# Kernel optimization log

Hardware: AMD Instinct MI355X
Metric: run time of the kernel (lower is better)

The kernel has to match this reference:

```python
import math
import jax, jax.numpy as jnp
from jax import lax
import numpy as np

D_MODEL = 1024
BATCH = 16
SEQ = 2048
DEPTH = 1

D_RNN = 1344
LRU_BLOCKS = 4
LRU_BLOCK_W = D_RNN // LRU_BLOCKS
CONV_W = 4
LRU_C = 8.0
N_HEADS = 16
HEAD_DIM = 64
N_KV_GROUPS = 4
HEADS_PER_GROUP = N_HEADS // N_KV_GROUPS
CMP_BLOCK = 32
CMP_STRIDE = 16
SEL_BLOCK = 64
N_SELECT = 16
WINDOW = 512
PHI_HIDDEN = 256
Q_BLOCK = 32
SEL_FORCED = 1e4
NEG_INF = -1e30
REL_BUCKETS = 32
REL_MAX_DIST = 128
D_FF = 4 * D_MODEL
NORM_EPS = 1e-6

Q_W = N_HEADS * HEAD_DIM
KV_W = N_KV_GROUPS * HEAD_DIM
SPLIT_SIZES = (D_RNN, D_RNN, Q_W, KV_W, KV_W, KV_W, KV_W, KV_W, KV_W, 3 * N_HEADS, D_MODEL, D_MODEL)
D_IN = 2 * D_RNN + Q_W + 6 * KV_W + 3 * N_HEADS + 2 * D_MODEL


def rmsnorm(x, g):
    xf = x.astype(jnp.float32)
    y = xf * lax.rsqrt(jnp.mean(xf * xf, axis=-1, keepdims=True) + NORM_EPS)
    return y.astype(x.dtype) * g


def t5_bucket(dist):
    max_exact = REL_BUCKETS // 2
    d = jnp.maximum(dist, 0)
    df = jnp.maximum(d.astype(jnp.float32), 1.0)
    large = max_exact + (jnp.log(df / max_exact) / math.log(REL_MAX_DIST / max_exact)
                         * (REL_BUCKETS - max_exact)).astype(jnp.int32)
    large = jnp.minimum(large, REL_BUCKETS - 1)
    return jnp.where(d < max_exact, d, large)


def masked_softmax(s, mask):
    p = jax.nn.softmax(jnp.where(mask, s.astype(jnp.float32), NEG_INF), axis=-1)
    return jnp.where(mask, p, 0.0)


def causal_depthwise_conv(x, w, b):
    y = lax.conv_general_dilated(x, w[:, None, :], window_strides=(1,), padding=[(CONV_W - 1, 0)],
                                 dimension_numbers=("NWC", "WIO", "NWC"),
                                 feature_group_count=x.shape[-1])
    return y + b


def block_diag_linear(x, w, b):
    xb = x.reshape(x.shape[0], x.shape[1], LRU_BLOCKS, LRU_BLOCK_W)
    y = jnp.einsum("btni,nij->btnj", xb, w) + b
    return y.reshape(x.shape)


def rg_lru(x, w_a, b_a, w_x, b_x, lam):
    r = jax.nn.sigmoid(block_diag_linear(x, w_a, b_a)).astype(jnp.float32)
    i = jax.nn.sigmoid(block_diag_linear(x, w_x, b_x))
    log_a = -LRU_C * r * jax.nn.softplus(-lam.astype(jnp.float32))
    a = jnp.exp(log_a)
    mult = jnp.sqrt(-jnp.expm1(2.0 * log_a))
    first = (jnp.arange(x.shape[1]) == 0)[None, :, None]
    mult = jnp.where(first, 1.0, mult)
    u = mult * (i * x).astype(jnp.float32)

    def combine(c1, c2):
        a1, b1 = c1
        a2, b2 = c2
        return a1 * a2, a2 * b1 + b2

    _, h = lax.associative_scan(combine, (a, u), axis=1)
    return h.astype(x.dtype)


def compress_blocks(z, pe, w1, w2):
    b, t = z.shape[0], z.shape[1]
    n_c = (t - CMP_BLOCK) // CMP_STRIDE + 1
    idx = jnp.arange(n_c)[:, None] * CMP_STRIDE + jnp.arange(CMP_BLOCK)[None, :]
    blk = z[:, idx] + pe[None, None, :, None, :]
    flat = blk.transpose(0, 3, 1, 2, 4).reshape(b, N_KV_GROUPS, n_c, CMP_BLOCK * HEAD_DIM)
    return jax.nn.gelu(flat @ w1, approximate=True) @ w2


def nsa_mixer(q, k_c, v_c, k_s, v_s, k_w, v_w, g_nsa, rel_bias,
              phi_k_pe, phi_k_w1, phi_k_w2, phi_v_pe, phi_v_w1, phi_v_w2,
              q_norm, kc_norm, ks_norm, kw_norm):
    B, T, _ = q.shape
    G, R, hd = N_KV_GROUPS, HEADS_PER_GROUP, HEAD_DIM
    qh = rmsnorm(q.reshape(B, T, N_HEADS, hd), q_norm) * (hd ** -0.5)
    qh = qh.reshape(B, T, G, R, hd).transpose(0, 2, 3, 1, 4)
    kv = lambda z: z.reshape(B, T, G, hd)
    kc = rmsnorm(compress_blocks(kv(k_c), phi_k_pe, phi_k_w1, phi_k_w2), kc_norm)
    vc = compress_blocks(kv(v_c), phi_v_pe, phi_v_w1, phi_v_w2)
    n_c = kc.shape[2]
    n_sblk = T // SEL_BLOCK
    ks = rmsnorm(kv(k_s), ks_norm).transpose(0, 2, 1, 3).reshape(B, G, n_sblk, SEL_BLOCK, hd)
    vs = kv(v_s).transpose(0, 2, 1, 3).reshape(B, G, n_sblk, SEL_BLOCK, hd)
    pad = ((0, 0), (0, 0), (WINDOW, 0), (0, 0))
    kw = jnp.pad(rmsnorm(kv(k_w), kw_norm).transpose(0, 2, 1, 3), pad)
    vw = jnp.pad(kv(v_w).transpose(0, 2, 1, 3), pad)
    gates = jax.nn.sigmoid(g_nsa.reshape(B, T, G, R, 3).transpose(0, 2, 3, 1, 4))
    bias_gr = rel_bias.T.reshape(G, R, REL_BUCKETS)

    cstart = jnp.arange(n_c) * CMP_STRIDE
    cend = cstart + CMP_BLOCK - 1
    sj = jnp.arange(n_sblk)
    cover = ((cstart[:, None] < (sj[None, :] + 1) * SEL_BLOCK)
             & (cend[:, None] >= sj[None, :] * SEL_BLOCK)).astype(jnp.float32)
    n_top = min(N_SELECT, n_sblk)
    L = n_top * SEL_BLOCK
    bi = jnp.arange(B)[:, None, None, None]
    gi = jnp.arange(G)[None, :, None, None]
    gi5 = jnp.arange(G)[None, :, None, None, None]
    ri5 = jnp.arange(R)[None, None, :, None, None]

    def attend_block(blk):
        t0 = blk * Q_BLOCK
        tq = t0 + jnp.arange(Q_BLOCK)
        qb = lax.dynamic_slice_in_dim(qh, t0, Q_BLOCK, axis=3)
        gb = lax.dynamic_slice_in_dim(gates, t0, Q_BLOCK, axis=3)
        s_c = (jnp.einsum("bgrqd,bgcd->bgrqc", qb, kc).astype(jnp.float32)
               + bias_gr[:, :, t5_bucket(tq[:, None] - cend[None, :])])
        p_c = masked_softmax(s_c, cend[None, :] <= tq[:, None])
        o_c = jnp.einsum("bgrqc,bgcd->bgrqd", p_c.astype(vc.dtype), vc)
        imp = jnp.einsum("bgrqc,cj->bgqj", p_c, cover)
        qblk = tq // SEL_BLOCK
        causal_j = sj[None, :] <= qblk[:, None]
        forced = causal_j & ((sj[None, :] == 0) | (sj[None, :] >= qblk[:, None] - 1))
        score = jnp.where(forced, SEL_FORCED, jnp.where(causal_j, imp, -1.0))
        top_v, top_i = lax.top_k(score, n_top)
        k_sel = ks[bi, gi, top_i].reshape(B, G, Q_BLOCK, L, hd)
        v_sel = vs[bi, gi, top_i].reshape(B, G, Q_BLOCK, L, hd)
        pos = top_i[..., None] * SEL_BLOCK + jnp.arange(SEL_BLOCK)
        mask_s = ((top_v >= 0.0)[..., None] & (pos <= tq[:, None, None])).reshape(B, G, Q_BLOCK, L)
        dist_s = tq[:, None] - pos.reshape(B, G, Q_BLOCK, L)
        s_s = (jnp.einsum("bgrqd,bgqld->bgrql", qb, k_sel).astype(jnp.float32)
               + bias_gr[gi5, ri5, t5_bucket(dist_s)[:, :, None]])
        p_s = masked_softmax(s_s, mask_s[:, :, None])
        o_s = jnp.einsum("bgrql,bgqld->bgrqd", p_s.astype(v_sel.dtype), v_sel)
        kwb = lax.dynamic_slice_in_dim(kw, t0, WINDOW + Q_BLOCK, axis=2)
        vwb = lax.dynamic_slice_in_dim(vw, t0, WINDOW + Q_BLOCK, axis=2)
        sk = t0 - WINDOW + jnp.arange(WINDOW + Q_BLOCK)
        dist_w = tq[:, None] - sk[None, :]
        mask_w = (dist_w >= 0) & (dist_w < WINDOW) & (sk[None, :] >= 0)
        s_w = (jnp.einsum("bgrqd,bgsd->bgrqs", qb, kwb).astype(jnp.float32)
               + bias_gr[:, :, t5_bucket(dist_w)])
        p_w = masked_softmax(s_w, mask_w)
        o_w = jnp.einsum("bgrqs,bgsd->bgrqd", p_w.astype(vwb.dtype), vwb)
        return gb[..., 0:1] * o_c + gb[..., 1:2] * o_s + gb[..., 2:3] * o_w

    o = lax.map(attend_block, jnp.arange(T // Q_BLOCK))
    return o.transpose(1, 0, 4, 2, 3, 5).reshape(B, T, Q_W)


def hybrid_layer(x, rel_bias, norm_mix, w_in, conv_w, conv_b, gate_a_w, gate_a_b, gate_x_w, gate_x_b,
                 lru_lambda, phi_k_pe, phi_k_w1, phi_k_w2, phi_v_pe, phi_v_w1, phi_v_w2,
                 q_norm, kc_norm, ks_norm, kw_norm, proj_a, proj_b, w_out,
                 norm_mlp, w_mlp_in, w_mlp_out):
    xn = rmsnorm(x, norm_mix)
    cuts = [int(c) for c in np.cumsum(SPLIT_SIZES)[:-1]]
    (u_rnn, u_gate, q, k_c, v_c, k_s, v_s, k_w, v_w, g_nsa, g_a, g_b) = jnp.split(xn @ w_in, cuts, axis=-1)
    h_a = rg_lru(causal_depthwise_conv(u_rnn, conv_w, conv_b), gate_a_w, gate_a_b, gate_x_w, gate_x_b, lru_lambda)
    y_a = h_a * jax.nn.gelu(u_gate, approximate=True)
    y_b = nsa_mixer(q, k_c, v_c, k_s, v_s, k_w, v_w, g_nsa, rel_bias,
                    phi_k_pe, phi_k_w1, phi_k_w2, phi_v_pe, phi_v_w1, phi_v_w2,
                    q_norm, kc_norm, ks_norm, kw_norm)
    merged = jax.nn.sigmoid(g_a) * (y_a @ proj_a) + jax.nn.sigmoid(g_b) * (y_b @ proj_b)
    h = x + merged @ w_out
    z = rmsnorm(h, norm_mlp) @ w_mlp_in
    return h + jnp.square(jax.nn.relu(z)) @ w_mlp_out


def setup_inputs(seed: int = 0) -> dict:
    key = jax.random.key(seed)
    ks = jax.random.split(key, 32)
    nrm = lambda k, shape, scale: jax.random.normal(k, shape, jnp.float32) * scale
    gain = lambda k, shape: 1.0 + 0.05 * jax.random.normal(k, shape, jnp.float32)
    a0 = jax.random.uniform(ks[9], (DEPTH, D_RNN), jnp.float32, minval=0.9, maxval=0.999)
    s = a0 ** (1.0 / LRU_C)
    lam = jnp.log(s) - jnp.log1p(-s)
    cw = CMP_BLOCK * HEAD_DIM
    return {
        "x": nrm(ks[0], (BATCH, SEQ, D_MODEL), 1.0),
        "norm_mix": gain(ks[1], (DEPTH, D_MODEL)),
        "w_in": nrm(ks[2], (DEPTH, D_MODEL, D_IN), D_MODEL ** -0.5),
        "conv_w": nrm(ks[3], (DEPTH, CONV_W, D_RNN), CONV_W ** -0.5),
        "conv_b": nrm(ks[4], (DEPTH, D_RNN), 0.1),
        "gate_a_w": nrm(ks[5], (DEPTH, LRU_BLOCKS, LRU_BLOCK_W, LRU_BLOCK_W), LRU_BLOCK_W ** -0.5),
        "gate_a_b": nrm(ks[6], (DEPTH, LRU_BLOCKS, LRU_BLOCK_W), 0.1),
        "gate_x_w": nrm(ks[7], (DEPTH, LRU_BLOCKS, LRU_BLOCK_W, LRU_BLOCK_W), LRU_BLOCK_W ** -0.5),
        "gate_x_b": nrm(ks[8], (DEPTH, LRU_BLOCKS, LRU_BLOCK_W), 0.1),
        "lru_lambda": lam,
        "phi_k_pe": nrm(ks[10], (DEPTH, CMP_BLOCK, HEAD_DIM), 0.1),
        "phi_k_w1": nrm(ks[11], (DEPTH, cw, PHI_HIDDEN), cw ** -0.5),
        "phi_k_w2": nrm(ks[12], (DEPTH, PHI_HIDDEN, HEAD_DIM), PHI_HIDDEN ** -0.5),
        "phi_v_pe": nrm(ks[13], (DEPTH, CMP_BLOCK, HEAD_DIM), 0.1),
        "phi_v_w1": nrm(ks[14], (DEPTH, cw, PHI_HIDDEN), cw ** -0.5),
        "phi_v_w2": nrm(ks[15], (DEPTH, PHI_HIDDEN, HEAD_DIM), PHI_HIDDEN ** -0.5),
        "q_norm": gain(ks[16], (DEPTH, HEAD_DIM)),
        "kc_norm": gain(ks[17], (DEPTH, HEAD_DIM)),
        "ks_norm": gain(ks[18], (DEPTH, HEAD_DIM)),
        "kw_norm": gain(ks[19], (DEPTH, HEAD_DIM)),
        "rel_bias": nrm(ks[20], (REL_BUCKETS, N_HEADS), 0.5),
        "proj_a": nrm(ks[21], (DEPTH, D_RNN, D_MODEL), D_RNN ** -0.5),
        "proj_b": nrm(ks[22], (DEPTH, Q_W, D_MODEL), Q_W ** -0.5),
        "w_out": nrm(ks[23], (DEPTH, D_MODEL, D_MODEL), D_MODEL ** -0.5),
        "norm_mlp": gain(ks[24], (DEPTH, D_MODEL)),
        "w_mlp_in": nrm(ks[25], (DEPTH, D_MODEL, D_FF), D_MODEL ** -0.5),
        "w_mlp_out": nrm(ks[26], (DEPTH, D_FF, D_MODEL), D_FF ** -0.5),
# ... rest of the reference not shown
```

## Files before the change

### kernel.hip

```cpp
#include <hip/hip_runtime.h>
#include <hip/hip_cooperative_groups.h>
#include <cstdio>
#include <cstdint>
#ifndef FASTMASK
#define FASTMASK 0xFFFFFFFFu
#endif
#define FAST(p) ((FASTMASK >> (p)) & 1u)
namespace cg = cooperative_groups;

typedef unsigned short bf16_t;
constexpr int NTHREADS = 512;
constexpr int LDS_BYTES = 163840;
constexpr size_t MiB = 1u << 20;

constexpr int NB = 16, T = 2048, D = 1024, M = NB * T;
constexpr int DRNN = 1344, BW = 336, QW = 1024, KVW = 256, NH = 16, HD = 64, NG = 4;
constexpr int DIN = 7344, DFF = 4096, NC = 127, NSB = 32, CROWS = NB * NG * NC;
constexpr int C_URNN = 0, C_UGATE = 1344, C_Q = 2688, C_KV = 3712, C_GN = 5248, C_GA = 5296, C_GB = 6320;
constexpr float EPS = 1e-6f, LOG2E = 1.4426950408889634f;
constexpr int YA_LD = 1408, XC_LD = 384;

constexpr size_t WS_RSTD = 1 * MiB, WS_RSTD2 = 1 * MiB + 512 * 1024, WS_KCC = 2 * MiB, WS_VCC = 4 * MiB, WS_SEL = 6 * MiB;
constexpr size_t WS_URNN = 52 * MiB, WS_UGATE = 136 * MiB, WS_Q = 220 * MiB, WS_KV = 284 * MiB  , WS_GN = 380 * MiB, WS_GA = 384 * MiB, WS_GB = 448 * MiB, WS_END = 512 * MiB;
constexpr size_t WS_PES = 1 * MiB + 448 * 1024  , WS_NORMS = 1 * MiB + 384 * 1024, WS_LAMC = 1 * MiB + 256 * 1024, WS_SSQ = 6 * MiB + 512 * 1024  ;
// ... 204 lines not shown
            PG8_LDA(At, 0, 1); PG8_STAGE(PG8_SA(0, 0), a2, voffA);
            PG8_BAR; PG8_WAIT_L(0); PG8_MMA(1, 0, At, B0); PG8_BAR; PG8_SCHED;
            PG8_STAGE(PG8_SB(0, 1), b2 + hstep, voffB);
            PG8_WAIT_V(6); PG8_BAR; PG8_MMA(1, 1, At, B1); PG8_BAR;
            PG8_LDB(B0, 1, 0); PG8_SCHED; PG8_LDA(At, 1, 0); PG8_STAGE(PG8_SA(0, 1), a2 + hstep, voffA);
            PG8_WAIT_L(8); PG8_BAR; PG8_WAIT_L(0); PG8_MMA(0, 0, At, B0); PG8_BAR; PG8_SCHED;
            PG8_LDB(B1, 1, 1); PG8_STAGE(PG8_SB(1, 0), b3, voffB);
            PG8_BAR; PG8_WAIT_L(0); PG8_MMA(0, 1, At, B1); PG8_BAR;
            PG8_LDA(At, 1, 1); PG8_STAGE(PG8_SA(1, 0), a3, voffA);
            PG8_BAR; PG8_WAIT_L(0); PG8_MMA(1, 0, At, B0); PG8_BAR; PG8_SCHED;
            PG8_STAGE(PG8_SB(1, 1), b3 + hstep, voffB);
            PG8_WAIT_V(6); PG8_BAR; PG8_MMA(1, 1, At, B1); PG8_BAR;
            }
        }
        if constexpr (ALIGN_EPI) { if (wr == 0) PG8_BAR; }
        if constexpr (!Epi::AFTER_DRAIN) { E(acc, cur, wr, wc, fr, fq); S.done(cur); }
        if (!has_next) break;
#pragma unroll
        for (int a = 0; a < 2; ++a)
#pragma unroll
            for (int b = 0; b < 2; ++b)
#pragma unroll
                for (int m = 0; m < 4; ++m)
#pragma unroll
                    for (int n = 0; n < 2; ++n) acc[a][b][m][n] = (f32x4){0.f, 0.f, 0.f, 0.f};
        cur = nxt; cA = nA; cB = nB; ++ui;
        if constexpr (ALIGN_EPI) { if (wr == 1) PG8_BAR; }
    }
    PG8_WAIT_V(0);
    if constexpr (!ALIGN_EPI) { if (wr == 0) PG8_BAR; }
    PG8_BAR;
    if constexpr (Epi::AFTER_DRAIN) { E.fused(acc, cur, wr, wc, fr, fq, lds, wid, lane); S.done(cur); }
#undef PG8_SA
#undef PG8_SB
#undef PG8_STAGE
#undef PG8_LDA
#undef PG8_LDB
#undef PG8_MMA
#undef PG8_WAIT_V
#undef PG8_WAIT_L
#undef PG8_BAR
#undef PG8_SCHED
}
}

namespace pg8 {
__device__ __forceinline__ float sigm(float x) { return __builtin_amdgcn_rcpf(1.f + __expf(-x)); }
__device__ __forceinline__ float gelu_t(float x) { const float u = 1.5957691216057308f * (x + 0.044715f * x * x * x); return x * __builtin_amdgcn_rcpf(1.f + __expf(-u)); }
__device__ __forceinline__ u32x4 pack8(const f32x4& a, const f32x4& b) { u32x4 w; w.x = cvt_pk_bf16(a[0], a[1]); w.y = cvt_pk_bf16(a[2], a[3]); w.z = cvt_pk_bf16(b[0], b[1]); w.w = cvt_pk_bf16(b[2], b[3]); return w; }
__device__ __forceinline__ void unpack8(const u32x4& w, f32x4& a, f32x4& b) {
    a[0] = __uint_as_float(w.x << 16); a[1] = __uint_as_float(w.x & 0xffff0000u); a[2] = __uint_as_float(w.y << 16); a[3] = __uint_as_float(w.y & 0xffff0000u);
    b[0] = __uint_as_float(w.z << 16); b[1] = __uint_as_float(w.z & 0xffff0000u); b[2] = __uint_as_float(w.w << 16); b[3] = __uint_as_float(w.w & 0xffff0000u); }

struct Ep1F {
    static constexpr bool PERM = true, AFTER_DRAIN = false;
    bf16_t *urnn, *ugate, *q, *kv, *gn, *ga; const PG8_LAS float* norms; bf16_t* flat; const PG8_LAS float* pes;
    __device__ __forceinline__ void operator()(const f32x4 (&acc)[2][2][4][2], const Unit& u, int wr, int wc, int fr, int fq) const {
        const int row0 = u.pm * BM + wr * 64 + fr, pn = u.pn;
        if (pn == 4 || pn == 5) {
            const PG8_LAS float* pe = pes + (pn - 4) * 2048; bf16_t* fl = flat + (size_t)(pn - 4) * 8192 * 2048;
#pragma unroll
            for (int ai = 0; ai < 2; ++ai)
#pragma unroll
                for (int m = 0; m < 4; ++m) { const int mt = row0 + ai * HALF + m * 16, b = mt >> 11, t = mt & (T - 1), c1 = t >> 4, l1 = t & 15; const size_t rb = (size_t)((b * 4 + wc) * NC + c1) * 2048;
#pragma unroll
                    for (int bj = 0; bj < 2; ++bj) { const int d0 = 32 * bj + 8 * fq; const f32x4 v0 = acc[ai][bj][m][0], v1 = acc[ai][bj][m][1];
                        if (c1 < NC) { const PG8_LAS float* p = pe + l1 * 64 + d0; *(u32x4*)(fl + rb + l1 * 64 + d0) = pack8(v0 + *(const PG8_LAS f32x4*)p, v1 + *(const PG8_LAS f32x4*)(p + 4)); }
                        if (c1 > 0) { const PG8_LAS float* p = pe + (l1 + 16) * 64 + d0; *(u32x4*)(fl + rb - 2048 + (l1 + 16) * 64 + d0) = pack8(v0 + *(const PG8_LAS f32x4*)p, v1 + *(const PG8_LAS f32x4*)(p + 4)); } } }
            return;
        }
        if (pn < 10) {
            const bool donorm = pn < 4 || pn == 6 || pn == 8; const PG8_LAS float* g = norms + (pn < 4 ? 0 : (pn == 6 ? 64 : 128)); const float sc = pn < 4 ? 0.125f * LOG2E : 1.f;
            bf16_t* base; int ld;
            if (pn < 4) { base = q + 256 * pn + 64 * wc + 8 * fq; ld = QW; } else { base = kv + (size_t)(pn - 4) * ((size_t)M * KVW) + 64 * wc + 8 * fq; ld = KVW; }
            f32x4 gv[2][2];
#pragma unroll
            for (int bj = 0; bj < 2; ++bj)
#pragma unroll
                for (int n = 0; n < 2; ++n) gv[bj][n] = donorm ? *(const PG8_LAS f32x4*)(g + 32 * bj + 8 * fq + 4 * n) : (f32x4){1.f, 1.f, 1.f, 1.f};
#pragma unroll
            for (int ai = 0; ai < 2; ++ai)
#pragma unroll
                for (int m = 0; m < 4; ++m) {
                    float ss = 0.f;
#pragma unroll
                    for (int bj = 0; bj < 2; ++bj)
#pragma unroll
                        for (int n = 0; n < 2; ++n) { const f32x4 v = acc[ai][bj][m][n]; ss += (v[0] * v[0] + v[1] * v[1]) + (v[2] * v[2] + v[3] * v[3]); }
                    ss += __shfl_xor(ss, 16); ss += __shfl_xor(ss, 32);
                    const float r = donorm ? rsqrtf(ss * (1.f / 64.f) + EPS) * sc : 1.f;
                    bf16_t* rowp = base + (size_t)(row0 + ai * HALF + m * 16) * ld;
#pragma unroll
                    for (int bj = 0; bj < 2; ++bj) *(u32x4*)(rowp + 32 * bj) = pack8(acc[ai][bj][m][0] * r * gv[bj][0], acc[ai][bj][m][1] * r * gv[bj][1]);
                }
        } else if (pn < 18) {
            bf16_t* base = ga + (pn < 14 ? (size_t)0 : (size_t)M * D) + 256 * ((pn - 10) & 3) + 32 * wc + 8 * fq;
#pragma unroll
            for (int ai = 0; ai < 2; ++ai)
#pragma unroll
                for (int m = 0; m < 4; ++m) { bf16_t* rowp = base + (size_t)(row0 + ai * HALF + m * 16) * D;
#pragma unroll
                    for (int bj = 0; bj < 2; ++bj) { f32x4 v0 = acc[ai][bj][m][0], v1 = acc[ai][bj][m][1];
#pragma unroll
                        for (int e = 0; e < 4; ++e) { v0[e] = sigm(v0[e]); v1[e] = sigm(v1[e]); }
                        *(u32x4*)(rowp + bj * HALF) = pack8(v0, v1); } }
        } else { seg3<0>(acc, pn, row0, wc, fq); seg3<1>(acc, pn, row0, wc, fq); }
// ... 110 lines not shown
                    *(u32x4*)(o + off + bj * HALF) = pack8(acc[ai][bj][m][0] * g0, acc[ai][bj][m][1] * g1); } }
    }
};
struct EpMergedF {
    static constexpr bool PERM = true, AFTER_DRAIN = false;
    const bf16_t* g; const bf16_t* t1; bf16_t* o;
    __device__ __forceinline__ void operator()(const f32x4 (&acc)[2][2][4][2], const Unit& u, int wr, int wc, int fr, int fq) const {
        const int row0 = u.pm * BM + wr * 64 + fr, col0 = u.pn * BM + wc * 32 + 8 * fq;
#pragma unroll
        for (int ai = 0; ai < 2; ++ai) {
            u32x4 gv[4][2], tv[4][2];
#pragma unroll
            for (int m = 0; m < 4; ++m) { const size_t off = (size_t)(row0 + ai * HALF + m * 16) * D + col0;
#pragma unroll
                for (int bj = 0; bj < 2; ++bj) { gv[m][bj] = *(const u32x4*)(g + off + bj * HALF); tv[m][bj] = *(const u32x4*)(t1 + off + bj * HALF); } }
#pragma unroll
            for (int m = 0; m < 4; ++m) { const size_t off = (size_t)(row0 + ai * HALF + m * 16) * D + col0;
#pragma unroll
                for (int bj = 0; bj < 2; ++bj) { f32x4 g0, g1, t0, t1v; unpack8(gv[m][bj], g0, g1); unpack8(tv[m][bj], t0, t1v);
                    *(u32x4*)(o + off + bj * HALF) = pack8(t0 + acc[ai][bj][m][0] * g0, t1v + acc[ai][bj][m][1] * g1); } }
            asm volatile("" ::: "memory");
        }
    }
};
struct EpHF {
    static constexpr bool PERM = true, AFTER_DRAIN = false;
    const float* x; float* h; bf16_t* hb; float* ssq;
    __device__ __forceinline__ void operator()(const f32x4 (&acc)[2][2][4][2], const Unit& u, int wr, int wc, int fr, int fq) const {
        const int row0 = u.pm * BM + wr * 64 + fr, col0 = u.pn * BM + wc * 32 + 8 * fq;
#pragma unroll
        for (int ai = 0; ai < 2; ++ai) {
            f32x4 xv[4][2][2];
#pragma unroll
            for (int m = 0; m < 4; ++m) { const size_t off = (size_t)(row0 + ai * HALF + m * 16) * D + col0;
#pragma unroll
                for (int bj = 0; bj < 2; ++bj) { xv[m][bj][0] = *(const f32x4*)(x + off + bj * HALF); xv[m][bj][1] = *(const f32x4*)(x + off + bj * HALF + 4); } }
#pragma unroll
            for (int m = 0; m < 4; ++m) { const size_t row = (size_t)(row0 + ai * HALF + m * 16), off = row * D + col0; float ss = 0.f;
#pragma unroll
                for (int bj = 0; bj < 2; ++bj) {
                    const f32x4 h0 = xv[m][bj][0] + acc[ai][bj][m][0], h1 = xv[m][bj][1] + acc[ai][bj][m][1];
                    *(u32x4*)(hb + off + bj * HALF) = pack8(h0, h1);
                    ss += (h0[0] * h0[0] + h0[1] * h0[1]) + (h0[2] * h0[2] + h0[3] * h0[3]) + (h1[0] * h1[0] + h1[1] * h1[1]) + (h1[2] * h1[2] + h1[3] * h1[3]); }
                ss += __shfl_xor(ss, 16); ss += __shfl_xor(ss, 32);
                if (fq == 0) ssq[row * 16 + 4 * u.pn + wc] = ss; }
            asm volatile("" ::: "memory");
        }
    }
};
struct EpZF {
    static constexpr bool PERM = true, AFTER_DRAIN = false;
    const PG8_LAS float* rtab; const float* ssq; bf16_t* z;
    __device__ __forceinline__ void operator()(const f32x4 (&acc)[2][2][4][2], const Unit& u, int wr, int wc, int fr, int fq) const {
        const int rl0 = wr * 64 + fr, row0 = u.pm * BM + rl0, col0 = u.pn * BM + wc * 32 + 8 * fq;
#pragma unroll
        for (int ai = 0; ai < 2; ++ai)
#pragma unroll
            for (int m = 0; m < 4; ++m) { const size_t row = (size_t)(row0 + ai * HALF + m * 16);
                float r;
                if (rtab) r = rtab[u.ord * 256 + rl0 + ai * HALF + m * 16];
                else { const f32x4 s0 = *(const f32x4*)(ssq + row * 16), s1 = *(const f32x4*)(ssq + row * 16 + 4), s2 = *(const f32x4*)(ssq + row * 16 + 8), s3 = *(const f32x4*)(ssq + row * 16 + 12);
                    const f32x4 st = (s0 + s1) + (s2 + s3); r = rsqrtf(((st[0] + st[1]) + (st[2] + st[3])) * (1.f / D) + EPS); }
#pragma unroll
                for (int bj = 0; bj < 2; ++bj) { f32x4 v0 = acc[ai][bj][m][0] * r, v1 = acc[ai][bj][m][1] * r;
#pragma unroll
                    for (int e = 0; e < 4; ++e) { v0[e] = v0[e] > 0.f ? v0[e] * v0[e] : 0.f; v1[e] = v1[e] > 0.f ? v1[e] * v1[e] : 0.f; }
                    *(u32x4*)(z + row * DFF + col0 + bj * HALF) = pack8(v0, v1); } }
    }
};
struct EpOutF {
    static constexpr bool PERM = true, AFTER_DRAIN = false;
    const bf16_t* hb; float* o;
    __device__ __forceinline__ void operator()(const f32x4 (&acc)[2][2][4][2], const Unit& u, int wr, int wc, int fr, int fq) const {
        const int row0 = u.pm * BM + wr * 64 + fr, col0 = u.pn * BM + wc * 32 + 8 * fq;
        u32x4 hv[2][4][2];
#pragma unroll
        for (int ai = 0; ai < 2; ++ai)
#pragma unroll
            for (int m = 0; m < 4; ++m) { const size_t off = (size_t)(row0 + ai * HALF + m * 16) * D + col0;
#pragma unroll
                for (int bj = 0; bj < 2; ++bj) hv[ai][m][bj] = *(const u32x4*)(hb + off + bj * HALF); }
#pragma unroll
        for (int ai = 0; ai < 2; ++ai)
#pragma unroll
            for (int m = 0; m < 4; ++m) { float* p = o + (size_t)(row0 + ai * HALF + m * 16) * D + col0;
#pragma unroll
                for (int bj = 0; bj < 2; ++bj) { f32x4 h0, h1; unpack8(hv[ai][m][bj], h0, h1); *(f32x4*)(p + bj * HALF) = h0 + acc[ai][bj][m][0]; *(f32x4*)(p + bj * HALF + 4) = h1 + acc[ai][bj][m][1]; } }
    }
};
}

namespace att {
using pg8::bf16x8; using pg8::f32x4; using pg8::u32x4;
typedef float f32x16 __attribute__((ext_vector_type(16)));
typedef short s16x4 __attribute__((ext_vector_type(4)));
typedef float f32x2_t __attribute__((ext_vector_type(2))); typedef __bf16 bf16x2_t __attribute__((ext_vector_type(2)));
constexpr int KROW = 144, VROW = 144, KT = 64 * KROW, VT = 64 * VROW;
__device__ __forceinline__ int vperm(int kv) { return (kv & ~12) | ((kv & 4) << 1) | ((kv & 8) >> 1); }
constexpr int L_K0 = 0, L_K1 = KT, L_V0 = 2 * KT, L_V1 = 2 * KT + VT, L_BT = 2 * KT + 2 * VT  , L_IMPG = L_BT + 4096 + 64, L_IMPL = L_IMPG + 33792, L_IMP = L_IMPL + 33792, L_SELM = L_IMP + 64 * 33 * 4, L_KC = L_SELM + 512  , VCROW = 272, L_VC = L_KC + 128 * KROW  , L_END = L_VC + 64 * VCROW;
static_assert(L_END <= 163840 - 512, "attention LDS map");
__device__ __forceinline__ int crow(int r, int hi) { return (r & 3) + 8 * (r >> 2) + 4 * hi; }
__device__ __forceinline__ float max3f(float a, float b, float c) { float r; asm("v_max3_f32 %0, %1, %2, %3" : "=v"(r) : "v"(a), "v"(b), "v"(c)); return r; }
__device__ __forceinline__ unsigned cvtpk(float lo, float hi) { f32x2_t v = {lo, hi}; bf16x2_t b = __builtin_convertvector(v, bf16x2_t); return __builtin_bit_cast(unsigned, b); }
__device__ __forceinline__ bf16x8 packp(const f32x16& p, int s) {
    u32x4 w; w.x = cvtpk(p[8 * s + 0], p[8 * s + 1]); w.y = cvtpk(p[8 * s + 2], p[8 * s + 3]); w.z = cvtpk(p[8 * s + 4], p[8 * s + 5]); w.w = cvtpk(p[8 * s + 6], p[8 * s + 7]);
    return __builtin_bit_cast(bf16x8, w); }
__device__ __forceinline__ bf16x8 kfrag(const unsigned char* kbuf, int st, int sp, int q32, int hi) { return *(const bf16x8*)(kbuf + (32 * st + q32) * KROW + (16 * sp + 8 * hi) * 2); }
__device__ __forceinline__ bf16x8 vfrag(const unsigned char* vbuf, int st, int s, int dt, int q32, int hi) { return *(const bf16x8*)(vbuf + (32 * dt + q32) * VROW + (32 * st + 16 * s + 8 * hi) * 2); }
__device__ __forceinline__ f32x16 qk_tile(const unsigned char* kbuf, int st, const bf16x8 (&qf)[4], int q32, int hi) {
    f32x16 s = {};
#pragma unroll
    for (int sp = 0; sp < 4; ++sp) s = __builtin_amdgcn_mfma_f32_32x32x16_bf16(kfrag(kbuf, st, sp, q32, hi), qf[sp], s, 0, 0, 0);
    return s; }
__device__ __forceinline__ void pv_tile(f32x16 (&o)[2], const unsigned char* vbuf, int st, const f32x16& p, int q32, int hi) {
#pragma unroll
    for (int s = 0; s < 2; ++s) { const bf16x8 pb = packp(p, s);
#pragma unroll
        for (int dt = 0; dt < 2; ++dt) o[dt] = __builtin_amdgcn_mfma_f32_32x32x16_bf16(vfrag(vbuf, st, s, dt, q32, hi), pb, o[dt], 0, 0, 0); }
}
struct Stage { u32x4 k, v; };
// ... 408 lines not shown
        for (int u = 0; u < 2; ++u)
#pragma unroll
            for (int j = 0; j < 4; ++j) s[u] += (v[u][j][0] * v[u][j][0] + v[u][j][1] * v[u][j][1]) + (v[u][j][2] * v[u][j][2] + v[u][j][3] * v[u][j][3]);
#pragma unroll
        for (int o = 1; o < 64; o <<= 1) { s[0] += __shfl_xor(s[0], o); s[1] += __shfl_xor(s[1], o); }
#pragma unroll
        for (int u = 0; u < 2; ++u) { const float r = rsqrtf(s[u] * (1.f / D) + EPS); if (lane == 0) RSTD[m0 + u] = r;
            unsigned long long* o8 = (unsigned long long*)(XB + (size_t)(m0 + u) * D) + lane;
#pragma unroll
            for (int j = 0; j < 4; ++j) { const pg8::f32x4 gg = *((const pg8::f32x4*)norm_mix + lane + 64 * j); const pg8::f32x4 y = v[u][j] * r * gg;
                o8[64 * j] = (unsigned long long)pg8::cvt_pk_bf16(y[0], y[1]) | ((unsigned long long)pg8::cvt_pk_bf16(y[2], y[3]) << 32); } }
    }
    for (size_t i = gtid; i < DRNN; i += GSZ) LAMC[i] = -8.f * log1pf(__expf(-lam[i])) * LOG2E;
    for (size_t i = gtid; i < 4096; i += GSZ) PES[i] = i < 2048 ? pe_k[i] : pe_v[i - 2048];
    for (size_t i = gtid; i < 192; i += GSZ) NORMS[i] = i < 64 ? q_norm[i] : (i < 128 ? ks_norm[i - 64] : kw_norm[i - 128]);
    {
        float* scr = ldsf + wave * (64 * 33);
        constexpr int I_WIN = (pg8::N1PAD / 32) * 16, I_W1 = 16 * 32;
        for (int it = gw; it < I_WIN + I_W1; it += NGW) {
            int r = it;
            if (r < I_WIN) { const int ch = r / 16, kb = r % 16; int c0, cv; pg8::win_src(ch, c0, cv); tr_item(w_in, DIN, D, c0, cv, nullptr, WIN_T, D, 32 * ch, 64 * kb, scr, lane); continue; } r -= I_WIN;
            { const int ch = r / 32, kb = r % 32; tr_item((ch >> 3) ? w1v : w1k, 256, 2048, (ch & 7) * 32, 32, nullptr, W1_T, 2048, 32 * ch, 64 * kb, scr, lane); }
        }
    }
    PHASE_END
    PHASE_BEGIN DECL_PTRS
    if (FAST(1)) {
        pg8::Gemm g{XB, WIN_T, M, pg8::N1PAD, D}; pg8::StaticOrder S; S.init(M, pg8::N1PAD, G, (int)blockIdx.x);
        PG8_LAS float* ctab = (PG8_LAS float*)(ldsl + 131072);
        for (int i = tid; i < 192; i += NTHREADS) ctab[i] = NORMS[i];
        for (int i = tid; i < 4096; i += NTHREADS) ctab[256 + i] = PES[i];
        __syncthreads();
        pg8::Ep1F E{URNN, UGATE, Q, KV, GN, GA, ctab, FLATK, ctab + 256};
        pg8::gemm_phase<pg8::Ep1F, pg8::StaticOrder, true, true>(ldsl, g, S, E);
#if (REPMASK >> 1) & 1
        pg8::gemm_phase<pg8::Ep1F, pg8::StaticOrder, true, true>(ldsl, g, S, E);
#endif
    } else {
        ngemm(ldsf, M, DIN, D, ALf32Scale{x, D, norm_mix}, BLf32{w_in, DIN}, Ep1{RSTD, URNN, UGATE, Q, KV, GN, GA, GB});
    }
    PHASE_END
    PHASE_BEGIN DECL_PTRS
    if (blockIdx.x >= 64) {
        float* scr = ldsf + wave * (64 * 33);
        constexpr int I_WG = 96 * 6, I_PA = 32 * 22, I_PB = 32 * 16, I_WO = 32 * 16, I_WMI = 128 * 16, I_WMO = 32 * 64;
        for (int it = ((int)blockIdx.x - 64) * 8 + wave; it < I_WG + I_PA + I_PB + I_WO + I_WMI + I_WMO; it += ((int)gridDim.x - 64) * 8) {
            int r = it;
            if (r < I_WG) { const int ch = r / 6, kb = r % 6, nb = ch / 24, rr = ch % 24, pn = rr >> 3, l0 = (rr & 7) * 32, bj = l0 >> 7, chn0 = 128 * pn + (l0 & 127);
                int cv = BW - chn0; cv = cv < 0 ? 0 : (cv > 32 ? 32 : cv);
                tr_item((bj ? gate_x_w : gate_a_w) + (size_t)nb * BW * BW, BW, BW, chn0, cv, nullptr, WG_T, XC_LD, 32 * ch, 64 * kb, scr, lane); continue; } r -= I_WG;
            if (r < I_PA) { const int ch = r / 22, kb = r % 22; tr_item(proj_a, D, DRNN, 32 * ch, 32, nullptr, PA_T, YA_LD, 32 * ch, 64 * kb, scr, lane); continue; } r -= I_PA;
            if (r < I_PB) { const int ch = r / 16, kb = r % 16; tr_item(proj_b, D, QW, 32 * ch, 32, nullptr, PB_T, QW, 32 * ch, 64 * kb, scr, lane); continue; } r -= I_PB;
            if (r < I_WO) { const int ch = r / 16, kb = r % 16; tr_item(w_out, D, D, 32 * ch, 32, nullptr, WO_T, D, 32 * ch, 64 * kb, scr, lane); continue; } r -= I_WO;
            if (r < I_WMI) { const int ch = r / 16, kb = r % 16; tr_item(w_mlp_in, DFF, D, 32 * ch, 32, norm_mlp, WMI_T, D, 32 * ch, 64 * kb, scr, lane); continue; } r -= I_WMI;
            { const int ch = r / 64, kb = r % 64; tr_item(w_mlp_out, D, DFF, 32 * ch, 32, nullptr, WMO_T, DFF, 32 * ch, 64 * kb, scr, lane); }
        }
    } else
    if (FAST(3)) {
        pg8::Gemm g{FLATK, W1_T, 16384, 512, 2048}; pg8::OrderC1 S{G, (int)blockIdx.x};
        pg8::EpGeluF E{HIDK, 256};
        pg8::gemm_phase<pg8::EpGeluF, pg8::OrderC1, true, true>(ldsl, g, S, E);
#if (REPMASK >> 3) & 1
        pg8::gemm_phase<pg8::EpGeluF, pg8::OrderC1, true, true>(ldsl, g, S, E);
#endif
    } else {
        ngemm(ldsf, 8192, 256, 2048, ALbf{FLATK, 2048}, BLf32{w1k, 256}, EpGelu{HIDK, 256});
        ngemm(ldsf, 8192, 256, 2048, ALbf{FLATV, 2048}, BLf32{w1v, 256}, EpGelu{HIDV, 256});
    }
    PHASE_END
    PHASE_BEGIN DECL_PTRS
    {
        const int vcu = (G % 8 == 0) ? ((int)blockIdx.x % 8) * (G / 8) + (int)blockIdx.x / 8 : (int)blockIdx.x;
#ifdef ATT_PROBE_MODE
#ifndef ATT_ABL
#define ATT_ABL 0
#endif
        for (int u = vcu; u < 256; u += G) {
            const int bg = u >> 2, s4 = u & 3;
            att::attn_bias_table(bg & 3, rel_bias, lds);
            att::attn_compress_l2(bg, HIDK, HIDV, w2k, w2v, kc_norm, lds);
#pragma unroll 1
            for (int i = 0; i < 8; ++i) { const int qblk = 8 * (i >> 1) + ((i & 1) ? 7 - s4 : s4);
                att::attn_unit<ATT_PROBE_MODE, ATT_ABL>(bg >> 2, bg & 3, qblk, Q, (bf16_t*)dob, KS, VS, KW, VW, GN, rel_bias, lds); }
        }
#endif
        for (int u = vcu; u < 256; u += G) {
            const int bg = u >> 2, s4 = u & 3;
            att::attn_bias_table(bg & 3, rel_bias, lds);
            att::attn_compress_l2(bg, HIDK, HIDV, w2k, w2v, kc_norm, lds);
#pragma unroll 1
            for (int i = 7; i >= 0; --i) { const int qblk = 8 * (i >> 1) + ((i & 1) ? 7 - s4 : s4);
                att::attn_unit<7>(bg >> 2, bg & 3, qblk, Q, Q, KS, VS, KW, VW, GN, rel_bias, lds); }
        }
    }
    for (unsigned it = (unsigned)gtid; it < 4u * (unsigned)(M / 8) * 48u; it += (unsigned)GSZ) {
        const unsigned ch = it % 48u, nr = it / 48u, run = nr & (unsigned)(M / 8 - 1), n = nr >> 12, m0 = run * 8u, t0 = m0 & (unsigned)(T - 1), j0 = ch * 8u;
        bf16_t* dst = XC + ((size_t)n * M + m0) * XC_LD + j0;
        if (j0 >= (unsigned)BW) {
#pragma unroll
            for (int i = 0; i < 8; ++i) *(pg8::u32x4*)(dst + (size_t)i * XC_LD) = (pg8::u32x4){0u, 0u, 0u, 0u};
            continue; }
        const unsigned c = n * BW + j0;
        pg8::u32x4 rows[11];
#pragma unroll
        for (int i = 0; i < 11; ++i) rows[i] = ((int)t0 - 3 + i >= 0) ? *(const pg8::u32x4*)(URNN + (size_t)(m0 - 3 + i) * DRNN + c) : (pg8::u32x4){0u, 0u, 0u, 0u};
        pg8::f32x4 w0[4], w1[4];
#pragma unroll
        for (int kk = 0; kk < 4; ++kk) { w0[kk] = *(const pg8::f32x4*)(conv_w + kk * DRNN + c); w1[kk] = *(const pg8::f32x4*)(conv_w + kk * DRNN + c + 4); }
        const pg8::f32x4 b0 = *(const pg8::f32x4*)(conv_b + c), b1 = *(const pg8::f32x4*)(conv_b + c + 4);
#pragma unroll
        for (int i = 0; i < 8; ++i) { pg8::f32x4 a0 = b0, a1 = b1;
#pragma unroll
            for (int kk = 0; kk < 4; ++kk) { pg8::f32x4 x0, x1; pg8::unpack8(rows[i + kk], x0, x1); a0 += w0[kk] * x0; a1 += w1[kk] * x1; }
            *(pg8::u32x4*)(dst + (size_t)i * XC_LD) = pg8::pack8(a0, a1); }
    }
    PHASE_END
    PHASE_BEGIN DECL_PTRS
    if (FAST(8)) {
        int kg = XC_LD; asm volatile("" : "+s"(kg));
        pg8::Gemm g{XC, WG_T, 4 * M, 4 * 768, kg}; pg8::OrderGate S{G, (int)blockIdx.x};
        pg8::EpGateF E{gate_a_b, gate_x_b, LAMC, XC, LA, UP};
        pg8::gemm_phase<pg8::EpGateF, pg8::OrderGate, true, true>(ldsl, g, S, E);
#if (REPMASK >> 8) & 1
        pg8::gemm_phase<pg8::EpGateF, pg8::OrderGate, true, true>(ldsl, g, S, E);
#endif
    } else {
    for (int n = 0; n < 4; ++n)
        ngemm(ldsf, M, 2 * BW, BW, ALbf{XC + (size_t)n * M * XC_LD, XC_LD}, BLgate{gate_a_w + (size_t)n * BW * BW, gate_x_w + (size_t)n * BW * BW},
              EpGate{n, gate_a_b, gate_x_b, lam, XC + (size_t)n * M * XC_LD, LA, UP});
    }
    PHASE_END
    PHASE_BEGIN_R DECL_PTRS
    for (size_t it = gtid; it < (size_t)NB * 64 * 336; it += GSZ) {
        const int slot = (int)(it % 336), bk = (int)(it / 336), kc = bk & 63, b = bk >> 6, c0 = 4 * slot; const size_t m0 = (size_t)b * T + 32 * kc;
        float h[4] = {0.f, 0.f, 0.f, 0.f}, sl[4] = {0.f, 0.f, 0.f, 0.f};
#pragma unroll 1
        for (int i0 = 0; i0 < 32; i0 += 8) {
            unsigned long long lw[8], uw[8];
#pragma unroll
            for (int i = 0; i < 8; ++i) { lw[i] = *(const unsigned long long*)(LA + (m0 + i0 + i) * DRNN + c0); uw[i] = *(const unsigned long long*)(UP + (m0 + i0 + i) * DRNN + c0); }
#pragma unroll
            for (int i = 0; i < 8; ++i)
#pragma unroll
                for (int e = 0; e < 4; ++e) { const float la = bf2f((bf16_t)(lw[i] >> (16 * e))), up = bf2f((bf16_t)(uw[i] >> (16 * e))); const float av = __builtin_amdgcn_exp2f(la);
                    const float mult = (kc == 0 && i0 + i == 0) ? 1.f : __builtin_amdgcn_sqrtf(fmaxf(0.f, 1.f - av * av)); h[e] = av * h[e] + mult * up; sl[e] += la; }
        }
        *(pg8::f32x4*)(CAR + (size_t)bk * DRNN + c0) = (pg8::f32x4){sl[0], sl[1], sl[2], sl[3]};
        *(pg8::f32x4*)(CBR + (size_t)bk * DRNN + c0) = (pg8::f32x4){h[0], h[1], h[2], h[3]};
    }
    PHASE_END
    PHASE_BEGIN_R DECL_PTRS
    for (size_t it = gtid; it < (size_t)NB * 64 * 352; it += GSZ) {
        const int slot = (int)(it % 352), bk = (int)(it / 352), kc = bk & 63, b = bk >> 6, c0 = 4 * slot; const size_t m0 = (size_t)b * T + 32 * kc;
        if (slot >= 336) { for (int i = 0; i < 32; ++i) *(unsigned long long*)(YA + (m0 + i) * YA_LD + c0) = 0ull; continue; }
        unsigned long long la_[8], ua_[8], ga_[8], lb_[8], ub_[8], gb_[8];
#define SC_LOAD(L_, U_, G_, i0_) _Pragma("unroll") for (int i = 0; i < 8; ++i) { L_[i] = *(const unsigned long long*)(LA + (m0 + (i0_) + i) * DRNN + c0); U_[i] = *(const unsigned long long*)(UP + (m0 + (i0_) + i) * DRNN + c0); G_[i] = *(const unsigned long long*)(UGATE + (m0 + (i0_) + i) * DRNN + c0); }
#define SC_SCAN(L_, U_, G_, i0_) _Pragma("unroll") for (int i = 0; i < 8; ++i) { float y[4]; \
            _Pragma("unroll") for (int e = 0; e < 4; ++e) { const float la = bf2f((bf16_t)(L_[i] >> (16 * e))), up = bf2f((bf16_t)(U_[i] >> (16 * e))); const float av = __builtin_amdgcn_exp2f(la); \
                const float mult = (kc == 0 && (i0_) + i == 0) ? 1.f : __builtin_amdgcn_sqrtf(fmaxf(0.f, 1.f - av * av)); h[e] = av * h[e] + mult * up; y[e] = h[e] * bf2f((bf16_t)(G_[i] >> (16 * e))); } \
            *(unsigned long long*)(YA + (m0 + (i0_) + i) * YA_LD + c0) = (unsigned long long)att::cvtpk(y[0], y[1]) | ((unsigned long long)att::cvtpk(y[2], y[3]) << 32); }
        SC_LOAD(la_, ua_, ga_, 0)
        float h[4] = {0.f, 0.f, 0.f, 0.f};
        for (int k0 = 0; k0 < kc; k0 += 16) {
            pg8::f32x4 sa[16], sb[16];
#pragma unroll
            for (int u = 0; u < 16; ++u) { const int k2 = k0 + u < kc ? k0 + u : kc - 1; sa[u] = *(const pg8::f32x4*)(CAR + (size_t)(b * 64 + k2) * DRNN + c0); sb[u] = *(const pg8::f32x4*)(CBR + (size_t)(b * 64 + k2) * DRNN + c0); }
#pragma unroll
            for (int u = 0; u < 16; ++u) if (k0 + u < kc) {
#pragma unroll
                for (int e = 0; e < 4; ++e) h[e] = __builtin_amdgcn_exp2f(sa[u][e]) * h[e] + sb[u][e]; }
        }
        SC_LOAD(lb_, ub_, gb_, 8)  SC_SCAN(la_, ua_, ga_, 0)
        SC_LOAD(la_, ua_, ga_, 16) SC_SCAN(lb_, ub_, gb_, 8)
        SC_LOAD(lb_, ub_, gb_, 24) SC_SCAN(la_, ua_, ga_, 16)
        SC_SCAN(lb_, ub_, gb_, 24)
#undef SC_LOAD
#undef SC_SCAN
    }
    PHASE_END
    PHASE_BEGIN DECL_PTRS
    if (FAST(10)) {
        pg8::Gemm g{YA, PA_T, M, D, YA_LD}; pg8::StaticOrder S; S.init(M, D, G, (int)blockIdx.x);
        pg8::EpT1F E{GA, T1};
        pg8::gemm_phase<pg8::EpT1F, pg8::StaticOrder, true, true>(ldsl, g, S, E);
#if (REPMASK >> 10) & 1
        pg8::gemm_phase<pg8::EpT1F, pg8::StaticOrder, true, true>(ldsl, g, S, E);
#endif
    } else ngemm(ldsf, M, D, DRNN, ALbf{YA, YA_LD}, BLf32{proj_a, D}, EpT1{GA, T1});
    if (FAST(11)) {
        pg8::Gemm g{Q, PB_T, M, D, QW}; pg8::StaticOrder S; S.init(M, D, G, (int)blockIdx.x);
        pg8::EpMergedF E{GB, T1, MERGED};
        pg8::gemm_phase<pg8::EpMergedF, pg8::StaticOrder, true, true>(ldsl, g, S, E);
#if (REPMASK >> 11) & 1
        pg8::gemm_phase<pg8::EpMergedF, pg8::StaticOrder, true, true>(ldsl, g, S, E);
#endif
    } else ngemm(ldsf, M, D, QW, ALbf{Q, QW}, BLf32{proj_b, D}, EpMerged{GB, T1, MERGED});
    PHASE_END
    PHASE_BEGIN DECL_PTRS
    if (FAST(12)) {
        pg8::Gemm g{MERGED, WO_T, M, D, D}; pg8::StaticOrder S; S.init(M, D, G, (int)blockIdx.x);
        pg8::EpHF E{x, H, HB, SSQ};
        pg8::gemm_phase<pg8::EpHF, pg8::StaticOrder, true, true>(ldsl, g, S, E);
#if (REPMASK >> 12) & 1
        pg8::gemm_phase<pg8::EpHF, pg8::StaticOrder, true, true>(ldsl, g, S, E);
#endif
    } else ngemm(ldsf, M, D, D, ALbf{MERGED, D}, BLf32{w_out, D}, EpH{x, H, HB});
    PHASE_END
    PHASE_BEGIN DECL_PTRS
    if (FAST(14)) {
        pg8::Gemm g{HB, WMI_T, M, DFF, D}; pg8::StaticOrder S; S.init(M, DFF, G, (int)blockIdx.x);
        PG8_LAS float* rtab = (PG8_LAS float*)(ldsl + 131072);
        bool tab_ok;
        { pg8::Unit uu; int i = 0;
          for (; i < 16 && S.next(i, uu); ++i) if (tid < 256) { const float* sp = SSQ + (size_t)(uu.pm * 256 + tid) * 16;
                const pg8::f32x4 s0 = *(const pg8::f32x4*)sp, s1 = *(const pg8::f32x4*)(sp + 4), s2 = *(const pg8::f32x4*)(sp + 8), s3 = *(const pg8::f32x4*)(sp + 12); const pg8::f32x4 st = (s0 + s1) + (s2 + s3);
                rtab[i * 256 + tid] = rsqrtf(((st[0] + st[1]) + (st[2] + st[3])) * (1.f / D) + EPS); }
          tab_ok = !(i == 16 && S.next(16, uu)); }
        __syncthreads();
        pg8::EpZF E{tab_ok ? rtab : (PG8_LAS float*)nullptr, SSQ, ZACT};
        pg8::gemm_phase<pg8::EpZF, pg8::StaticOrder, true, true>(ldsl, g, S, E);
#if (REPMASK >> 14) & 1
        pg8::gemm_phase<pg8::EpZF, pg8::StaticOrder, true, true>(ldsl, g, S, E);
#endif
    } else ngemm(ldsf, M, DFF, D, ALbfScale{HB, D, norm_mlp}, BLf32{w_mlp_in, DFF}, EpZ{SSQ, ZACT});
    PHASE_END
    PHASE_BEGIN DECL_PTRS
    if (FAST(15)) {
        pg8::Gemm g{ZACT, WMO_T, M, D, DFF}; pg8::StaticOrder S; S.init(M, D, G, (int)blockIdx.x);
        pg8::EpOutF E{HB, H};
        pg8::gemm_phase<pg8::EpOutF, pg8::StaticOrder, true, true>(ldsl, g, S, E);
// ... 30 lines not shown
```

Measured before the change: 2.010 ms.

## Widen MLP-in epilogue stores via DPP lane exchange and simplify RG-LRU scan loop

The squared-ReLU MLP-in epilogue now swaps half-tiles between lanes with a DPP row rotate, so each lane writes 32 contiguous bytes per row instead of two strided 16-byte chunks. The w_mlp_in transpose permutes its output channels to match, which keeps the Z layout consistent for the following GEMM. The RG-LRU scan phase also replaces the manually software-pipelined double-buffered loads with a simple 8-row rolled loop and shrinks the carry-prefix batch from 16 to 8. The intent is better store coalescing and lower register pressure, at the risk of exposing more load latency in the scan.

```diff
diff --git a/kernel.hip b/kernel.hip
--- a/kernel.hip
+++ b/kernel.hip
@@ -280,6 +280,15 @@
     a[0] = __uint_as_float(w.x << 16); a[1] = __uint_as_float(w.x & 0xffff0000u); a[2] = __uint_as_float(w.y << 16); a[3] = __uint_as_float(w.y & 0xffff0000u);
     b[0] = __uint_as_float(w.z << 16); b[1] = __uint_as_float(w.z & 0xffff0000u); b[2] = __uint_as_float(w.w << 16); b[3] = __uint_as_float(w.w & 0xffff0000u); }
 
+__host__ __device__ __forceinline__ int wide_src(int ch) { return (ch & ~7) | (2 * (ch & 3) + ((ch >> 2) & 1)); }
+__device__ __forceinline__ u32x4 ror8(const u32x4& v) { u32x4 r;
+    r.x = (unsigned)__builtin_amdgcn_mov_dpp((int)v.x, 0x128, 0xf, 0xf, true); r.y = (unsigned)__builtin_amdgcn_mov_dpp((int)v.y, 0x128, 0xf, 0xf, true);
+    r.z = (unsigned)__builtin_amdgcn_mov_dpp((int)v.z, 0x128, 0xf, 0xf, true); r.w = (unsigned)__builtin_amdgcn_mov_dpp((int)v.w, 0x128, 0xf, 0xf, true); return r; }
+__device__ __forceinline__ u32x4 sel4(bool c, const u32x4& a, const u32x4& b) { u32x4 r; r.x = c ? a.x : b.x; r.y = c ? a.y : b.y; r.z = c ? a.z : b.z; r.w = c ? a.w : b.w; return r; }
+__device__ __forceinline__ void wide_store(bf16_t* p, size_t ld8, bool lo, const u32x4& w0, const u32x4& w1) {
+    const u32x4 rcv = ror8(sel4(lo, w1, w0));
+    *(u32x4*)p = sel4(lo, w0, rcv); *(u32x4*)(p + ld8) = sel4(lo, rcv, w1); }
+
 struct Ep1F {
     static constexpr bool PERM = true, AFTER_DRAIN = false;
     bf16_t *urnn, *ugate, *q, *kv, *gn, *ga; const PG8_LAS float* norms; bf16_t* flat; const PG8_LAS float* pes;
@@ -496,7 +505,8 @@
     static constexpr bool PERM = true, AFTER_DRAIN = false;
     const PG8_LAS float* rtab; const float* ssq; bf16_t* z;
     __device__ __forceinline__ void operator()(const f32x4 (&acc)[2][2][4][2], const Unit& u, int wr, int wc, int fr, int fq) const {
-        const int rl0 = wr * 64 + fr, row0 = u.pm * BM + rl0, col0 = u.pn * BM + wc * 32 + 8 * fq;
+        const int rl0 = wr * 64 + fr, row0 = u.pm * BM + rl0; const bool lo = fr < 8;
+        bf16_t* zb = z + (size_t)(row0 - (lo ? 0 : 8)) * DFF + u.pn * BM + wc * 64 + (lo ? 0 : 32) + 8 * fq;
 #pragma unroll
         for (int ai = 0; ai < 2; ++ai)
 #pragma unroll
@@ -505,11 +515,13 @@
                 if (rtab) r = rtab[u.ord * 256 + rl0 + ai * HALF + m * 16];
                 else { const f32x4 s0 = *(const f32x4*)(ssq + row * 16), s1 = *(const f32x4*)(ssq + row * 16 + 4), s2 = *(const f32x4*)(ssq + row * 16 + 8), s3 = *(const f32x4*)(ssq + row * 16 + 12);
                     const f32x4 st = (s0 + s1) + (s2 + s3); r = rsqrtf(((st[0] + st[1]) + (st[2] + st[3])) * (1.f / D) + EPS); }
+                u32x4 w[2];
 #pragma unroll
                 for (int bj = 0; bj < 2; ++bj) { f32x4 v0 = acc[ai][bj][m][0] * r, v1 = acc[ai][bj][m][1] * r;
 #pragma unroll
                     for (int e = 0; e < 4; ++e) { v0[e] = v0[e] > 0.f ? v0[e] * v0[e] : 0.f; v1[e] = v1[e] > 0.f ? v1[e] * v1[e] : 0.f; }
-                    *(u32x4*)(z + row * DFF + col0 + bj * HALF) = pack8(v0, v1); } }
+                    w[bj] = pack8(v0, v1); }
+                wide_store(zb + (size_t)(ai * HALF + m * 16) * DFF, (size_t)8 * DFF, lo, w[0], w[1]); }
     }
 };
 struct EpOutF {
@@ -1024,7 +1036,7 @@
             if (r < I_PA) { const int ch = r / 22, kb = r % 22; tr_item(proj_a, D, DRNN, 32 * ch, 32, nullptr, PA_T, YA_LD, 32 * ch, 64 * kb, scr, lane); continue; } r -= I_PA;
             if (r < I_PB) { const int ch = r / 16, kb = r % 16; tr_item(proj_b, D, QW, 32 * ch, 32, nullptr, PB_T, QW, 32 * ch, 64 * kb, scr, lane); continue; } r -= I_PB;
             if (r < I_WO) { const int ch = r / 16, kb = r % 16; tr_item(w_out, D, D, 32 * ch, 32, nullptr, WO_T, D, 32 * ch, 64 * kb, scr, lane); continue; } r -= I_WO;
-            if (r < I_WMI) { const int ch = r / 16, kb = r % 16; tr_item(w_mlp_in, DFF, D, 32 * ch, 32, norm_mlp, WMI_T, D, 32 * ch, 64 * kb, scr, lane); continue; } r -= I_WMI;
+            if (r < I_WMI) { const int ch = r / 16, kb = r % 16; tr_item(w_mlp_in, DFF, D, 32 * pg8::wide_src(ch), 32, norm_mlp, WMI_T, D, 32 * ch, 64 * kb, scr, lane); continue; } r -= I_WMI;
             { const int ch = r / 64, kb = r % 64; tr_item(w_mlp_out, D, DFF, 32 * ch, 32, nullptr, WMO_T, DFF, 32 * ch, 64 * kb, scr, lane); }
         }
     } else
@@ -1125,29 +1137,28 @@
     for (size_t it = gtid; it < (size_t)NB * 64 * 352; it += GSZ) {
         const int slot = (int)(it % 352), bk = (int)(it / 352), kc = bk & 63, b = bk >> 6, c0 = 4 * slot; const size_t m0 = (size_t)b * T + 32 * kc;
         if (slot >= 336) { for (int i = 0; i < 32; ++i) *(unsigned long long*)(YA + (m0 + i) * YA_LD + c0) = 0ull; continue; }
-        unsigned long long la_[8], ua_[8], ga_[8], lb_[8], ub_[8], gb_[8];
-#define SC_LOAD(L_, U_, G_, i0_) _Pragma("unroll") for (int i = 0; i < 8; ++i) { L_[i] = *(const unsigned long long*)(LA + (m0 + (i0_) + i) * DRNN + c0); U_[i] = *(const unsigned long long*)(UP + (m0 + (i0_) + i) * DRNN + c0); G_[i] = *(const unsigned long long*)(UGATE + (m0 + (i0_) + i) * DRNN + c0); }
-#define SC_SCAN(L_, U_, G_, i0_) _Pragma("unroll") for (int i = 0; i < 8; ++i) { float y[4]; \
-            _Pragma("unroll") for (int e = 0; e < 4; ++e) { const float la = bf2f((bf16_t)(L_[i] >> (16 * e))), up = bf2f((bf16_t)(U_[i] >> (16 * e))); const float av = __builtin_amdgcn_exp2f(la); \
-                const float mult = (kc == 0 && (i0_) + i == 0) ? 1.f : __builtin_amdgcn_sqrtf(fmaxf(0.f, 1.f - av * av)); h[e] = av * h[e] + mult * up; y[e] = h[e] * bf2f((bf16_t)(G_[i] >> (16 * e))); } \
-            *(unsigned long long*)(YA + (m0 + (i0_) + i) * YA_LD + c0) = (unsigned long long)att::cvtpk(y[0], y[1]) | ((unsigned long long)att::cvtpk(y[2], y[3]) << 32); }
-        SC_LOAD(la_, ua_, ga_, 0)
         float h[4] = {0.f, 0.f, 0.f, 0.f};
-        for (int k0 = 0; k0 < kc; k0 += 16) {
-            pg8::f32x4 sa[16], sb[16];
-#pragma unroll
-            for (int u = 0; u < 16; ++u) { const int k2 = k0 + u < kc ? k0 + u : kc - 1; sa[u] = *(const pg8::f32x4*)(CAR + (size_t)(b * 64 + k2) * DRNN + c0); sb[u] = *(const pg8::f32x4*)(CBR + (size_t)(b * 64 + k2) * DRNN + c0); }
-#pragma unroll
-            for (int u = 0; u < 16; ++u) if (k0 + u < kc) {
+        for (int k0 = 0; k0 < kc; k0 += 8) {
+            pg8::f32x4 sa[8], sb[8];
+#pragma unroll
+            for (int u = 0; u < 8; ++u) { const int k2 = k0 + u < kc ? k0 + u : kc - 1; sa[u] = *(const pg8::f32x4*)(CAR + (size_t)(b * 64 + k2) * DRNN + c0); sb[u] = *(const pg8::f32x4*)(CBR + (size_t)(b * 64 + k2) * DRNN + c0); }
+#pragma unroll
+            for (int u = 0; u < 8; ++u) if (k0 + u < kc) {
 #pragma unroll
                 for (int e = 0; e < 4; ++e) h[e] = __builtin_amdgcn_exp2f(sa[u][e]) * h[e] + sb[u][e]; }
         }
-        SC_LOAD(lb_, ub_, gb_, 8)  SC_SCAN(la_, ua_, ga_, 0)
-        SC_LOAD(la_, ua_, ga_, 16) SC_SCAN(lb_, ub_, gb_, 8)
-        SC_LOAD(lb_, ub_, gb_, 24) SC_SCAN(la_, ua_, ga_, 16)
-        SC_SCAN(lb_, ub_, gb_, 24)
-#undef SC_LOAD
-#undef SC_SCAN
+#pragma unroll 1
+        for (int i0 = 0; i0 < 32; i0 += 8) {
+            unsigned long long lw[8], uw[8], gw[8];
+#pragma unroll
+            for (int i = 0; i < 8; ++i) { lw[i] = *(const unsigned long long*)(LA + (m0 + i0 + i) * DRNN + c0); uw[i] = *(const unsigned long long*)(UP + (m0 + i0 + i) * DRNN + c0); gw[i] = *(const unsigned long long*)(UGATE + (m0 + i0 + i) * DRNN + c0); }
+#pragma unroll
+            for (int i = 0; i < 8; ++i) { float y[4];
+#pragma unroll
+                for (int e = 0; e < 4; ++e) { const float la = bf2f((bf16_t)(lw[i] >> (16 * e))), up = bf2f((bf16_t)(uw[i] >> (16 * e))); const float av = __builtin_amdgcn_exp2f(la);
+                    const float mult = (kc == 0 && i0 + i == 0) ? 1.f : __builtin_amdgcn_sqrtf(fmaxf(0.f, 1.f - av * av)); h[e] = av * h[e] + mult * up; y[e] = h[e] * bf2f((bf16_t)(gw[i] >> (16 * e))); }
+                *(unsigned long long*)(YA + (m0 + i0 + i) * YA_LD + c0) = (unsigned long long)att::cvtpk(y[0], y[1]) | ((unsigned long long)att::cvtpk(y[2], y[3]) << 32); }
+        }
     }
     PHASE_END
     PHASE_BEGIN DECL_PTRS
```

Measured after the change: 2.009 ms. Within noise of the previous version (-0.1%).
